# Kernel tuning notes

Measured on AMD Instinct MI355X. Metric: run time of the kernel, lower is better.

Reference implementation:

```python
"""Hybrid chunk-causal streaming-encoder trunk (interleaved token mixers).

Layer i uses token mixer (i mod 3): 0 = differential attention (NoPE, block-causal
chunk mask), 1 = S5 grouped complex-diagonal state space (ZOH, associative scan, GLU),
2 = multi-scale retention (chunkwise recurrent, rotary, per-head decay).
Every layer: x += mixer(rmsnorm(x)); x += sqrelu_mlp(rmsnorm(x)). Final rmsnorm.

Input  x: (BATCH, SEQ, D_MODEL) float32
Output  : (BATCH, SEQ, D_MODEL)
"""
import math
import jax, jax.numpy as jnp
from jax import lax

D_MODEL = 2048
BATCH = 4
SEQ = 4096
DEPTH = 4

CHUNK = 64
N_MIXERS = 3
EPS = 1e-6
DA_HEAD_DIM = 128
DA_HEADS = D_MODEL // (2 * DA_HEAD_DIM)
DA_VALUE_DIM = 2 * DA_HEAD_DIM
Q_BLOCK = 128
S5_GROUP = 16
S5_GROUPS = D_MODEL // S5_GROUP
S5_STATE = 64
S5_DT_MIN = 0.001
S5_DT_MAX = 0.1
RET_QK_DIM = 256
RET_HEADS = D_MODEL // RET_QK_DIM
RET_V_DIM = 2 * RET_QK_DIM
ROPE_BASE = 10000.0
D_FF = 4 * D_MODEL
N_A = (DEPTH + N_MIXERS - 1) // N_MIXERS
N_B = (DEPTH + N_MIXERS - 2) // N_MIXERS
N_C = DEPTH // N_MIXERS


F32 = jnp.float32


def rmsnorm(x, g):
    xf = x.astype(F32)
    y = xf * lax.rsqrt(jnp.mean(xf * xf, axis=-1, keepdims=True) + EPS)
    return (y * g.astype(F32)).astype(x.dtype)


def rotary(t, pos):
    half = t.shape[-1] // 2
    inv = 1.0 / (ROPE_BASE ** jnp.linspace(0.0, 1.0, half, dtype=F32))
    ang = pos[:, None] * inv[None, :]
    cos = jnp.cos(ang)[None, :, None, :]
    sin = jnp.sin(ang)[None, :, None, :]
    t1, t2 = t[..., :half], t[..., half:]
    return jnp.concatenate([t1 * cos - t2 * sin, t1 * sin + t2 * cos], axis=-1)


def diff_attention(h, w_in, lam_p, subln_g, w_out, lambda_init):
    B, S, D = h.shape
    q, k, v = jnp.split(h @ w_in, 3, axis=-1)
    q = q.reshape(B, S, DA_HEADS, 2, DA_HEAD_DIM).astype(F32) * DA_HEAD_DIM ** -0.5
    k = k.reshape(B, S, DA_HEADS, 2, DA_HEAD_DIM).astype(F32)
    v = v.reshape(B, S, DA_HEADS, DA_VALUE_DIM).astype(F32)
    lp = lam_p.astype(F32)
    lam = jnp.exp(jnp.sum(lp[0] * lp[1])) - jnp.exp(jnp.sum(lp[2] * lp[3])) + lambda_init
    n_blk = S // Q_BLOCK
    k_chunk = jnp.arange(S) // CHUNK
    q_blocks = q.reshape(B, n_blk, Q_BLOCK, DA_HEADS, 2, DA_HEAD_DIM).swapaxes(0, 1)

    def block(args):
        qb, bi = args
        q_chunk = (bi * Q_BLOCK + jnp.arange(Q_BLOCK)) // CHUNK
        mask = k_chunk[None, :] <= q_chunk[:, None]
        s = jnp.einsum('bqhtd,bkhtd->bhtqk', qb, k)
        p = jax.nn.softmax(jnp.where(mask, s, -jnp.inf), axis=-1)
        pd = p[:, :, 0] - lam * p[:, :, 1]
        return jnp.einsum('bhqk,bkhe->bqhe', pd, v)

    o = lax.map(block, (q_blocks, jnp.arange(n_blk)))
    o = o.swapaxes(0, 1).reshape(B, S, DA_HEADS, DA_VALUE_DIM)
    o = o * lax.rsqrt(jnp.mean(o * o, axis=-1, keepdims=True) + EPS)
    o = o * subln_g.astype(F32) * (1.0 - lambda_init)
    return o.reshape(B, S, D).astype(h.dtype) @ w_out


def _scan_combine(first, second):
    a1r, a1i, b1r, b1i = first
    a2r, a2i, b2r, b2i = second
    ar = a2r * a1r - a2i * a1i
    ai = a2r * a1i + a2i * a1r
    br = a2r * b1r - a2i * b1i + b2r
    bi = a2r * b1i + a2i * b1r + b2i
    return (ar, ai, br, bi)


def s5_mixer(h, a_re, a_im, log_dt, b_re, b_im, c_re, c_im, d_skip, w_glu):
    B, S, D = h.shape
    lam_re = a_re.astype(F32)
    lam_im = a_im.astype(F32)
    dt = jnp.exp(log_dt.astype(F32))[:, None]
    mag = jnp.exp(lam_re * dt)
    ab_re = mag * jnp.cos(lam_im * dt)
    ab_im = mag * jnp.sin(lam_im * dt)
    den = lam_re * lam_re + lam_im * lam_im
    nr, ni = ab_re - 1.0, ab_im
    coef_re = (nr * lam_re + ni * lam_im) / den
    coef_im = (ni * lam_re - nr * lam_im) / den
    br, bim = b_re.astype(F32), b_im.astype(F32)
    bb_re = coef_re[..., None] * br - coef_im[..., None] * bim
    bb_im = coef_re[..., None] * bim + coef_im[..., None] * br
    cr, ci = c_re.astype(F32), c_im.astype(F32)
    a_seq_re = jnp.broadcast_to(ab_re, (S, S5_GROUPS, S5_STATE))
    a_seq_im = jnp.broadcast_to(ab_im, (S, S5_GROUPS, S5_STATE))
    u = h.astype(F32).reshape(B, S, S5_GROUPS, S5_GROUP)

    def per_sequence(u_s):
        bu_re = jnp.einsum('sgc,gpc->sgp', u_s, bb_re)
        bu_im = jnp.einsum('sgc,gpc->sgp', u_s, bb_im)
        _, _, x_re, x_im = lax.associative_scan(
            _scan_combine, (a_seq_re, a_seq_im, bu_re, bu_im), axis=0)
        return jnp.einsum('sgp,gcp->sgc', x_re, cr) - jnp.einsum('sgp,gcp->sgc', x_im, ci)

    y = lax.map(per_sequence, u).reshape(B, S, D)
    y = y + d_skip.astype(F32) * h.astype(F32)
    g = jax.nn.gelu(y).astype(h.dtype)
    val, gate = jnp.split(g @ w_glu, 2, axis=-1)
    return val * jax.nn.sigmoid(gate)


def retention_mixer(h, w_in, w_out):
    B, S, D = h.shape
    proj = h @ w_in
    q, k, v, g = jnp.split(proj, [D, 2 * D, 4 * D], axis=-1)
    pos = jnp.arange(S, dtype=F32)
    q = rotary(q.reshape(B, S, RET_HEADS, RET_QK_DIM).astype(F32), pos)
    k = rotary(k.reshape(B, S, RET_HEADS, RET_QK_DIM).astype(F32), pos) * RET_QK_DIM ** -0.5
    v = v.reshape(B, S, RET_HEADS, RET_V_DIM).astype(F32)
    log_gamma = jnp.log(1.0 - jnp.exp2(-5.0 - jnp.arange(RET_HEADS, dtype=F32)))
    idx = jnp.arange(CHUNK, dtype=F32)
    intra_decay = jnp.exp(log_gamma[:, None, None] * jnp.abs(idx[:, None] - idx[None, :]))
    q_decay = jnp.exp(log_gamma[None, :] * (idx[:, None] + 1.0))
    k_decay = jnp.exp(log_gamma[None, :] * (CHUNK - 1.0 - idx[:, None]))
    chunk_decay = jnp.exp(log_gamma * CHUNK)
    n_ch = S // CHUNK

    def to_chunks(t):
        return t.reshape(B, n_ch, CHUNK, *t.shape[2:]).swapaxes(0, 1)

    def step(R, inp):
        qc, kc, vc = inp
        s = jnp.einsum('bnhd,bmhd->bhnm', qc, kc) * intra_decay
        o = jnp.einsum('bhnm,bmhe->bnhe', s, vc)
        o = o + jnp.einsum('bnhd,bhde->bnhe', qc * q_decay[..., None], R)
        R = R * chunk_decay[None, :, None, None] + jnp.einsum(
            'bmhd,bmhe->bhde', kc * k_decay[..., None], vc)
        return R, o

    R0 = jnp.zeros((B, RET_HEADS, RET_QK_DIM, RET_V_DIM), F32)
    _, o = lax.scan(step, R0, (to_chunks(q), to_chunks(k), to_chunks(v)))
    o = o.swapaxes(0, 1).reshape(B, S, RET_HEADS, RET_V_DIM)
    o = o * lax.rsqrt(jnp.mean(o * o, axis=-1, keepdims=True) + EPS)
    o = (jax.nn.silu(g.astype(F32)) * o.reshape(B, S, RET_HEADS * RET_V_DIM)).astype(h.dtype)
    return o @ w_out


def sqrelu_mlp(h, w1, w2):
    a = jax.nn.relu(h @ w1)
    return (a * a) @ w2


def setup_inputs(seed: int = 0) -> dict:
    key = jax.random.key(seed)
    ks = jax.random.split(key, 24)
    D = D_MODEL

    def w(k, shape, fan_in):
        return jax.random.normal(k, shape, F32) * fan_in ** -0.5

    def gain(k, shape):
        return 1.0 + 0.02 * jax.random.normal(k, shape, F32)

    G, P, C = S5_GROUPS, S5_STATE, S5_GROUP
    return {
        "x": jax.random.normal(ks[0], (BATCH, SEQ, D), F32),
        "norm_mix": gain(ks[1], (DEPTH, D)),
        "norm_mlp": gain(ks[2], (DEPTH, D)),
        "norm_final": gain(ks[3], (D,)),
        "a_w_in": w(ks[4], (N_A, D, 3 * D), D),
        "a_lambda": 0.1 * jax.random.normal(ks[5], (N_A, 4, DA_HEAD_DIM), F32),
        "a_subln": gain(ks[6], (N_A, DA_VALUE_DIM)),
        "a_w_out": w(ks[7], (N_A, D, D), D),
        "b_a_re": -0.5 + 0.01 * jax.random.normal(ks[8], (N_B, G, P), F32),
        "b_a_im": jnp.pi * jnp.arange(P, dtype=F32)[None, None, :]
                  + 0.01 * jax.random.normal(ks[9], (N_B, G, P), F32),
        "b_log_dt": jax.random.uniform(ks[10], (N_B, G), F32,
                                       math.log(S5_DT_MIN), math.log(S5_DT_MAX)),
        "b_b_re": w(ks[11], (N_B, G, P, C), 2 * C),
        "b_b_im": w(ks[12], (N_B, G, P, C), 2 * C),
        "b_c_re": w(ks[13], (N_B, G, C, P), 2 * P),
        "b_c_im": w(ks[14], (N_B, G, C, P), 2 * P),
        "b_d": jax.random.normal(ks[15], (N_B, D), F32),
        "b_w_glu": w(ks[16], (N_B, D, 2 * D), D),
        "c_w_in": w(ks[17], (N_C, D, 6 * D), D),
        "c_w_out": w(ks[18], (N_C, 2 * D, D), 2 * D),
        "mlp_w1": w(ks[19], (DEPTH, D, D_FF), D),
        "mlp_w2": w(ks[20], (DEPTH, D_FF, D), D_FF),
    }


def reference(x, norm_mix, norm_mlp, norm_final, a_w_in, a_lambda, a_subln, a_w_out,
              b_a_re, b_a_im, b_log_dt, b_b_re, b_b_im, b_c_re, b_c_im, b_d, b_w_glu,
              c_w_in, c_w_out, mlp_w1, mlp_w2):
    for i in range(DEPTH):
        kind = i % N_MIXERS
        j = i // N_MIXERS
        h = rmsnorm(x, norm_mix[i])
        if kind == 0:
            lambda_init = 0.8 - 0.6 * math.exp(-0.3 * i)
            mix = diff_attention(h, a_w_in[j], a_lambda[j], a_subln[j], a_w_out[j], lambda_init)
        elif kind == 1:
            mix = s5_mixer(h, b_a_re[j], b_a_im[j], b_log_dt[j], b_b_re[j], b_b_im[j],
                           b_c_re[j], b_c_im[j], b_d[j], b_w_glu[j])
        else:
            mix = retention_mixer(h, c_w_in[j], c_w_out[j])
        x = x + mix
        x = x + sqrelu_mlp(rmsnorm(x, norm_mlp[i]), mlp_w1[i], mlp_w2[i])
    return rmsnorm(x, norm_final)
```

## Files before the change

### kernel.hip

```cpp
#include <hip/hip_runtime.h>
#include <hip/hip_cooperative_groups.h>
#include <cstdio>
#include <cstdint>
namespace cg = cooperative_groups;

#define LAS __attribute__((address_space(3)))
typedef unsigned short bf16_t;
typedef short bf16x8 __attribute__((ext_vector_type(8)));
typedef short s16x4 __attribute__((ext_vector_type(4)));
typedef float f32x4 __attribute__((ext_vector_type(4)));
typedef float f32x2 __attribute__((ext_vector_type(2)));
typedef float f32x16 __attribute__((ext_vector_type(16)));
typedef unsigned u32x4 __attribute__((ext_vector_type(4)));
typedef unsigned u32x2 __attribute__((ext_vector_type(2)));

constexpr int T_ = 16384, D_ = 2048, S_ = 4096;
constexpr float EPS_ = 1e-6f;
constexpr int LDS_BYTES = 156672;

constexpr size_t SZ_A_IN = 6144ull * 2048 * 2, SZ_A_OUT = 2048ull * 2048 * 2, SZ_W1 = 8192ull * 2048 * 2;
constexpr size_t OFF_WT_A_IN = 0;
constexpr size_t OFF_WT_A_OUT = OFF_WT_A_IN + 2 * SZ_A_IN;
constexpr size_t OFF_WT_GLU = OFF_WT_A_OUT + 2 * SZ_A_OUT;
constexpr size_t OFF_WT_C_IN = OFF_WT_GLU + 4096ull * 2048 * 2;
constexpr size_t OFF_WT_C_OUT = OFF_WT_C_IN + 12288ull * 2048 * 2;
constexpr size_t OFF_WT_W1 = OFF_WT_C_OUT + 2048ull * 4096 * 2;
constexpr size_t OFF_WT_W2 = OFF_WT_W1 + 4 * SZ_W1;
constexpr size_t OFF_XB = OFF_WT_W2 + 4 * SZ_W1;
constexpr size_t OFF_BIG = OFF_XB + (size_t)T_ * D_ * 2;
constexpr size_t OFF_OA = OFF_BIG + (size_t)T_ * 12288 * 2;
constexpr size_t OFF_SS = OFF_OA + (size_t)T_ * 4096 * 2;
constexpr size_t OFF_RSSQ = OFF_SS + 9ull * T_ * 4;
constexpr size_t OFF_ROT = OFF_RSSQ + (size_t)T_ * 8 * 4;
constexpr size_t OFF_S5B = OFF_ROT + 4096ull * 128 * 8;
constexpr size_t OFF_S5C = OFF_S5B + 128ull * 128 * 16 * 2;
constexpr size_t OFF_S5AB = OFF_S5C + 128ull * 16 * 128 * 2;
constexpr size_t WS_END = OFF_S5AB + 128ull * 64 * 8;
constexpr size_t OFF_SSP = WS_END;
constexpr size_t OFF_RSQP = OFF_SSP + 9ull * 32 * T_ * 4;
constexpr size_t OFF_RSFIN = OFF_RSQP + 8ull * T_ * 8 * 4;
constexpr size_t OFF_BAR = OFF_RSFIN + (size_t)T_ * 4;
constexpr size_t OFF_PAR = OFF_BAR + 256;
constexpr int PAR_GMIX = 0, PAR_NFINAL = 2048, PAR_LAM = 4096, PAR_SUBLN = 5120, PAR_BD = 5632, PAR_N = 7680;
constexpr size_t WS_NEED = OFF_PAR + PAR_N * 4;
constexpr size_t OFF_ATT_SCR = OFF_BIG + (size_t)T_ * 6144 * 2;

struct Params {
    const float* x; const float* norm_mix; const float* norm_mlp; const float* norm_final;
    const float* a_w_in; const float* a_lambda; const float* a_subln; const float* a_w_out;
    const float* b_a_re; const float* b_a_im; const float* b_log_dt; const float* b_b_re; const float* b_b_im;
    const float* b_c_re; const float* b_c_im; const float* b_d; const float* b_w_glu;
    const float* c_w_in; const float* c_w_out; const float* mlp_w1; const float* mlp_w2;
    float* out; unsigned char* ws;
};

__device__ __forceinline__ unsigned cvt_pk_bf16(float lo, float hi) { unsigned r; asm volatile("v_cvt_pk_bf16_f32 %0, %1, %2" : "=v"(r) : "v"(lo), "v"(hi)); return r; }
__device__ __forceinline__ float bf2f(unsigned short b) { return __uint_as_float(((unsigned)b) << 16); }
__device__ __forceinline__ float bflo(unsigned w) { return __uint_as_float(w << 16); }
__device__ __forceinline__ float bfhi(unsigned w) { return __uint_as_float(w & 0xffff0000u); }
__device__ __forceinline__ unsigned short f2bf(float f) { return (unsigned short)(cvt_pk_bf16(f, 0.f) & 0xffffu); }

__device__ __forceinline__ int otid() { int t = threadIdx.x; asm volatile("" : "+v"(t)); return t; }
__device__ __forceinline__ int obid() { int t = blockIdx.x; asm volatile("" : "+s"(t)); return t; }

namespace pg8 {
constexpr int BM = 256, BK = 64, HALF = 128, HTB = HALF * BK * 2, STAGE_BYTES = 8 * HTB, NXCD = 8, WGM = 8;
__device__ __forceinline__ int lds_byte(int r, int c) { const int st = (r >> 4) * 2 + (c >> 5), rr = r & 15, cc = c & 31, ob = rr * 64 + cc * 2; return st * 1024 + (ob ^ (((ob >> 9) & 1) << 5)); }
__device__ __forceinline__ void stage_rc(int b, int& R, int& C) { const int st = b / 1024, sb = b % 1024, swz = sb ^ (((sb >> 9) & 1) << 5); R = (st >> 1) * 16 + swz / 64; C = (st & 1) * 32 + (swz % 64) / 2; }
struct Unit { int pm, pn; };
struct Gemm { const bf16_t* A; const bf16_t* Bt; int M, N, K; };
struct StaticOrder {
    int nM, nN, nwg, G, c;
    __device__ void init(int M, int N, int G_, int c_) { nM = M / BM; nN = N / BM; nwg = nM * nN; G = G_; c = c_; }
    __device__ bool next(int i, Unit& u) const {
        const long L = (long)i * G + c; if (L >= nwg) return false;
        int wgid = (int)L; { const int q = nwg / NXCD, r = nwg % NXCD, xcd = wgid % NXCD, off = wgid / NXCD; wgid = (xcd < r ? xcd * (q + 1) : r * (q + 1) + (xcd - r) * q) + off; }
        const int nig = WGM * nN, gid = wgid / nig, fm = gid * WGM, gsz = (nM - fm) < WGM ? (nM - fm) : WGM;
        u.pm = fm + ((wgid % nig) % gsz); u.pn = (wgid % nig) / gsz; return true;
    }
};

#define GAS __attribute__((address_space(1)))
struct EpiBf {
    bf16_t* O; int ldc; const float* ss; int mode; const f32x2* rot;
    __device__ __forceinline__ void operator()(const f32x4 (&acc)[2][2][4][2], const Unit& u, int wr, int wc, int fr, int fq) const {
        const int row0 = u.pm * BM + wr * 64 + fr, colt = u.pn * BM + wc * 32 + 8 * fq;
        int sub = 0;
        if (mode == 1) sub = 1;
        else if (mode == 2) { sub = u.pn < 8 ? 2 : (u.pn < 16 ? 3 : (u.pn < 32 ? 0 : 4)); }
        const GAS float* ssg = (const GAS float*)ss + (size_t)(fq * 8) * T_ + row0;
        float rs8[8];
#pragma unroll
        for (int r = 0; r < 8; ++r) { float a = 0.f;
#pragma unroll
            for (int sl = 0; sl < 8; ++sl) a += ssg[(size_t)sl * T_ + (r >> 2) * HALF + (r & 3) * 16];
            rs8[r] = a; }
#pragma unroll
        for (int r = 0; r < 8; ++r) { float a = rs8[r]; a += __shfl_xor(a, 16); a += __shfl_xor(a, 32); rs8[r] = rsqrtf(a * (1.0f / D_) + EPS_); }
        GAS bf16_t* Og = (GAS bf16_t*)O;
        if (sub == 2 || sub == 3) {
            const GAS f32x2* rotg = (const GAS f32x2*)rot + wc * 32 + 8 * fq;
#pragma unroll
            for (int ai = 0; ai < 2; ++ai) {
                f32x2 cs[4][2][4];
#pragma unroll
                for (int m = 0; m < 4; ++m) { const int row = row0 + ai * HALF + m * 16; const GAS f32x2* rp = rotg + (size_t)(row & (S_ - 1)) * 128;
#pragma unroll
                    for (int n = 0; n < 2; ++n)
#pragma unroll
                        for (int j = 0; j < 4; ++j) cs[m][n][j] = rp[n * 4 + j]; }
#pragma unroll
                for (int m = 0; m < 4; ++m) { const int row = row0 + ai * HALF + m * 16;
                    float ksc = rs8[ai * 4 + m];
                    if (sub == 3) { const float lgam = logf(1.0f - exp2f(-5.0f - (float)(u.pn - 8))); ksc *= 0.0625f * __expf(lgam * (float)(63 - (row & 63))); }
                    GAS bf16_t* rowp = Og + (size_t)row * ldc + colt;
                    u32x4 w1, w2;
#pragma unroll
                    for (int n = 0; n < 2; ++n) {
                        const f32x4 t1 = acc[ai][0][m][n] * ksc, t2 = acc[ai][1][m][n] * ksc;
                        f32x4 o1, o2;
#pragma unroll
                        for (int j = 0; j < 4; ++j) { const f32x2 c2 = cs[m][n][j]; o1[j] = t1[j] * c2.x - t2[j] * c2.y; o2[j] = t1[j] * c2.y + t2[j] * c2.x; }
                        w1[2 * n] = cvt_pk_bf16(o1[0], o1[1]); w1[2 * n + 1] = cvt_pk_bf16(o1[2], o1[3]); w2[2 * n] = cvt_pk_bf16(o2[0], o2[1]); w2[2 * n + 1] = cvt_pk_bf16(o2[2], o2[3]);
                    }
                    *(GAS u32x4*)(rowp) = w1; *(GAS u32x4*)(rowp + HALF) = w2;
                }
            }
        } else {
#pragma unroll
            for (int ai = 0; ai < 2; ++ai)
#pragma unroll
                for (int m = 0; m < 4; ++m) {
                    const int row = row0 + ai * HALF + m * 16;
                    const float rs = rs8[ai * 4 + m];
                    GAS bf16_t* rowp = Og + (size_t)row * ldc + colt;
#pragma unroll
                    for (int bj = 0; bj < 2; ++bj) {
                        u32x4 w;
#pragma unroll
                        for (int n = 0; n < 2; ++n) {
                            f32x4 v = acc[ai][bj][m][n] * rs;
                            if (sub == 1) {
#pragma unroll
                                for (int j = 0; j < 4; ++j) { const float r = fmaxf(v[j], 0.f); v[j] = r * r; }
                            } else if (sub == 4) {
#pragma unroll
                                for (int j = 0; j < 4; ++j) v[j] = v[j] / (1.0f + __expf(-v[j]));
                            }
                            w[2 * n] = cvt_pk_bf16(v[0], v[1]); w[2 * n + 1] = cvt_pk_bf16(v[2], v[3]);
                        }
                        *(GAS u32x4*)(rowp + bj * HALF) = w;
                    }
                }
        }
    }
};
struct EpiRes {
    const float* xin; float* xout; bf16_t* xb; float* ssn; int glu;
    __device__ __forceinline__ void operator()(const f32x4 (&acc)[2][2][4][2], const Unit& u, int wr, int wc, int fr, int fq) const {
        const int row0 = u.pm * BM + wr * 64 + fr;
        const GAS float* xi = (const GAS float*)xin; GAS float* xo = (GAS float*)xout; GAS bf16_t* xbg = (GAS bf16_t*)xb; GAS float* ssg = (GAS float*)ssn;
        if (glu) {
            const size_t cb = (size_t)u.pn * HALF + wc * 32 + 8 * fq;
#pragma unroll
            for (int ai = 0; ai < 2; ++ai) {
                f32x4 xv[4][2];
#pragma unroll
                for (int m = 0; m < 4; ++m)
#pragma unroll
                    for (int n = 0; n < 2; ++n) xv[m][n] = *(const GAS f32x4*)(xi + (size_t)(row0 + ai * HALF + m * 16) * D_ + cb + n * 4);
#pragma unroll
                for (int m = 0; m < 4; ++m) {
                    const int row = row0 + ai * HALF + m * 16; const size_t off = (size_t)row * D_ + cb;
                    float sq = 0.f; u32x4 w;
#pragma unroll
                    for (int n = 0; n < 2; ++n) {
                        const f32x4 va = acc[ai][0][m][n], ga = acc[ai][1][m][n];
                        f32x4 x4 = xv[m][n];
#pragma unroll
                        for (int j = 0; j < 4; ++j) { x4[j] += va[j] / (1.0f + __expf(-ga[j])); sq += x4[j] * x4[j]; }
                        *(GAS f32x4*)(xo + off + n * 4) = x4;
                        w[2 * n] = cvt_pk_bf16(x4[0], x4[1]); w[2 * n + 1] = cvt_pk_bf16(x4[2], x4[3]);
                    }
                    *(GAS u32x4*)(xbg + off) = w;
                    sq += __shfl_xor(sq, 16); sq += __shfl_xor(sq, 32);
                    if (fq == 0) atomicAdd((float*)ssn + (size_t)((u.pn >> 1) * 4 + wc) * T_ + row, sq);
                }
            }
        } else {
            const size_t cb = (size_t)u.pn * BM + wc * 32 + 8 * fq;
#pragma unroll
            for (int ai = 0; ai < 2; ++ai) {
                f32x4 xv[4][2][2];
#pragma unroll
                for (int m = 0; m < 4; ++m)
// ... 595 lines not shown
    pg[0] = *(const u32x2*)gsrc; pg[1] = *(const u32x2*)(gsrc + 16);
    for (int ch = 0; ch < 64; ++ch) {
        __syncthreads();
        cg2[0] = pg[0]; cg2[1] = pg[1];
#pragma unroll
        for (int j = 0; j < 4; ++j) {
            *(u32x4*)(Qs + lane * QS + wid * 32 + j * 8) = pq[j];
            *(u32x4*)(Ks + lane * QS + wid * 32 + j * 8) = pk[j];
            const unsigned kw[4] = {pk[j].x, pk[j].y, pk[j].z, pk[j].w};
#pragma unroll
            for (int i = 0; i < 4; ++i) {
                KTs[(wid * 32 + j * 8 + 2 * i) * TS + lane] = (bf16_t)(kw[i] & 0xffffu);
                KTs[(wid * 32 + j * 8 + 2 * i + 1) * TS + lane] = (bf16_t)(kw[i] >> 16);
            }
        }
        { const unsigned vw[4] = {pv.x, pv.y, pv.z, pv.w};
#pragma unroll
          for (int i = 0; i < 4; ++i) { VTs[(wid * 8 + 2 * i) * TS + lane] = (bf16_t)(vw[i] & 0xffffu); VTs[(wid * 8 + 2 * i + 1) * TS + lane] = (bf16_t)(vw[i] >> 16); } }
#pragma unroll
        for (int ei = 0; ei < 4; ++ei)
#pragma unroll
            for (int di = 0; di < 2; ++di) { u32x2 w; w.x = cvt_pk_bf16(R[ei][di][0], R[ei][di][1]); w.y = cvt_pk_bf16(R[ei][di][2], R[ei][di][3]);
                *(u32x2*)(RTs + (16 * ei + fr) * QS + wid * 32 + 16 * di + 4 * fq) = w; }
        if (ch + 1 < 64) {
            const size_t adv = (size_t)(ch + 1) * 64 * 12288;
#pragma unroll
            for (int j = 0; j < 4; ++j) { pq[j] = *(const u32x4*)(qsrc + adv + j * 8); pk[j] = *(const u32x4*)(ksrc + adv + j * 8); }
            pv = *(const u32x4*)(vsrc + adv);
            pg[0] = *(const u32x2*)(gsrc + adv); pg[1] = *(const u32x2*)(gsrc + adv + 16);
        }
        __syncthreads();
        {
            f32x4 sacc[2] = {{0.f, 0.f, 0.f, 0.f}, {0.f, 0.f, 0.f, 0.f}};
#pragma unroll
            for (int ks = 0; ks < 8; ++ks) {
                const bf16x8 af = *(const bf16x8*)(Qs + (16 * mi + fr) * QS + ks * 32 + fq * 8);
#pragma unroll
                for (int t = 0; t < 2; ++t) { const bf16x8 bf = *(const bf16x8*)(Ks + (16 * (ni0 + t) + fr) * QS + ks * 32 + fq * 8);
                    sacc[t] = __builtin_amdgcn_mfma_f32_16x16x32_bf16(bf, af, sacc[t], 0, 0, 0); }
            }
#pragma unroll
            for (int t = 0; t < 2; ++t) { u32x2 w; w.x = cvt_pk_bf16(sacc[t][0] * idec[t][0], sacc[t][1] * idec[t][1]); w.y = cvt_pk_bf16(sacc[t][2] * idec[t][2], sacc[t][3] * idec[t][3]);
                *(u32x2*)(Ss + (16 * mi + fr) * TS + 16 * (ni0 + t) + 4 * fq) = w; }
        }
        __syncthreads();
        {
            f32x4 oi[2] = {{0.f, 0.f, 0.f, 0.f}, {0.f, 0.f, 0.f, 0.f}}, oc[2] = {{0.f, 0.f, 0.f, 0.f}, {0.f, 0.f, 0.f, 0.f}};
#pragma unroll
            for (int ks = 0; ks < 2; ++ks) {
                const bf16x8 af = *(const bf16x8*)(Ss + (16 * mi + fr) * TS + ks * 32 + fq * 8);
#pragma unroll
                for (int t = 0; t < 2; ++t) { const bf16x8 bf = *(const bf16x8*)(VTs + (16 * (ni0 + t) + fr) * TS + ks * 32 + fq * 8);
                    oi[t] = __builtin_amdgcn_mfma_f32_16x16x32_bf16(bf, af, oi[t], 0, 0, 0); }
            }
#pragma unroll
            for (int ks = 0; ks < 8; ++ks) {
                const bf16x8 af = *(const bf16x8*)(Qs + (16 * mi + fr) * QS + ks * 32 + fq * 8);
#pragma unroll
                for (int t = 0; t < 2; ++t) { const bf16x8 bf = *(const bf16x8*)(RTs + (16 * (ni0 + t) + fr) * QS + ks * 32 + fq * 8);
                    oc[t] = __builtin_amdgcn_mfma_f32_16x16x32_bf16(bf, af, oc[t], 0, 0, 0); }
            }
            const size_t tok = tokb + (size_t)ch * 64 + 16 * mi + fr;
            float sq = 0.f;
#pragma unroll
            for (int t = 0; t < 2; ++t) {
                const int e = sl * 64 + 16 * (ni0 + t) + 4 * fq;
                const u32x2 gw = cg2[t];
                f32x4 ov = oi[t] + oc[t] * qdec;
                sq += ov[0] * ov[0] + ov[1] * ov[1] + ov[2] * ov[2] + ov[3] * ov[3];
                u32x2 w; w.x = cvt_pk_bf16(ov[0] * bflo(gw.x), ov[1] * bfhi(gw.x)); w.y = cvt_pk_bf16(ov[2] * bflo(gw.y), ov[3] * bfhi(gw.y));
                *(u32x2*)(ao + tok * 4096 + h * 512 + e) = w;
            }
            sq += __shfl_xor(sq, 16); sq += __shfl_xor(sq, 32);
            if (fq == 0) atomicAdd(rssq + (size_t)(sl * 4 + mi) * 0 + (size_t)sl * (T_ * 8) + tok * 8 + h, sq);
        }
#pragma unroll
        for (int ei = 0; ei < 4; ++ei)
#pragma unroll
            for (int di = 0; di < 2; ++di) R[ei][di] *= cdec;
#pragma unroll
        for (int ks = 0; ks < 2; ++ks) {
            bf16x8 bfk[2];
#pragma unroll
            for (int di = 0; di < 2; ++di) bfk[di] = *(const bf16x8*)(KTs + (wid * 32 + 16 * di + fr) * TS + ks * 32 + fq * 8);
#pragma unroll
            for (int ei = 0; ei < 4; ++ei) { const bf16x8 af = *(const bf16x8*)(VTs + (16 * ei + fr) * TS + ks * 32 + fq * 8);
#pragma unroll
                for (int di = 0; di < 2; ++di) R[ei][di] = __builtin_amdgcn_mfma_f32_16x16x32_bf16(bfk[di], af, R[ei][di], 0, 0, 0); }
        }
    }
}

__device__ __forceinline__ void ret2_phase(const Params& p) {
    bf16_t* ao = (bf16_t*)(p.ws + OFF_OA); const float* rssq = (const float*)(p.ws + OFF_RSQP);
    const size_t nvec = (size_t)T_ * 4096 / 8;
    for (size_t i = (size_t)obid() * 512 + otid(); i < nvec; i += (size_t)gridDim.x * 512) {
        const size_t t = i >> 9; const int hh = (int)((i & 511) >> 6);
        float rsum = 0.f;
#pragma unroll
        for (int sl = 0; sl < 8; ++sl) rsum += rssq[(size_t)sl * (T_ * 8) + t * 8 + hh];
        const float rs = rsqrtf(rsum * (1.0f / 512.0f) + EPS_);
        u32x4 w = *(u32x4*)(ao + i * 8);
        w.x = cvt_pk_bf16(bflo(w.x) * rs, bfhi(w.x) * rs); w.y = cvt_pk_bf16(bflo(w.y) * rs, bfhi(w.y) * rs);
        w.z = cvt_pk_bf16(bflo(w.z) * rs, bfhi(w.z) * rs); w.w = cvt_pk_bf16(bflo(w.w) * rs, bfhi(w.w) * rs);
        *(u32x4*)(ao + i * 8) = w;
    }
}

__device__ __forceinline__ void final_phase(const Params& p) {
    const float* ss = (const float*)(p.ws + OFF_SSP) + (size_t)8 * 32 * T_;
    const int tid = otid();
    const f32x4 g = *(const f32x4*)((const float*)(p.ws + OFF_PAR) + PAR_NFINAL + tid * 4);
    for (int row = obid(); row < T_; row += gridDim.x) {
        float ssum = ss[(size_t)(tid & 31) * T_ + row];
#pragma unroll
        for (int o = 16; o > 0; o >>= 1) ssum += __shfl_xor(ssum, o);
        const float rs = rsqrtf(ssum * (1.0f / D_) + EPS_);
        f32x4 v = *(f32x4*)(p.out + (size_t)row * D_ + tid * 4);
        v = v * rs * g;
        *(f32x4*)(p.out + (size_t)row * D_ + tid * 4) = v;
    }
}

enum { OP_PREP = 0, OP_A_IN, OP_ATTN, OP_A_OUT, OP_S5A, OP_S5C, OP_GLU, OP_C_IN, OP_RET, OP_RET2, OP_C_OUT, OP_W1, OP_W2, OP_FINAL };
#ifndef PHMASK
#define PHMASK 0xffff
#endif
#define PHON(b) ((PHMASK >> (b)) & 1)
constexpr int NPH = 23;
__device__ const unsigned char PROG_OP[NPH] = { OP_PREP,
    OP_A_IN, OP_ATTN, OP_A_OUT, OP_W1, OP_W2,
    OP_S5A, OP_S5C, OP_GLU, OP_W1, OP_W2,
    OP_C_IN, OP_RET, OP_RET2, OP_C_OUT, OP_W1, OP_W2,
    OP_A_IN, OP_ATTN, OP_A_OUT, OP_W1, OP_W2,
    OP_FINAL };
__device__ const unsigned char PROG_LAYER[NPH] = { 0, 0, 0, 0, 0, 0, 1, 1, 1, 1, 1, 2, 2, 2, 2, 2, 2, 3, 3, 3, 3, 3, 3 };

struct GemmDesc { unsigned long long a_off, b_off; int N, K, ss_idx, mode; };
#define GD_NONE {0, 0, 0, 0, 0, 0}
#define GD_A_IN(L)  {OFF_XB, OFF_WT_A_IN + (L / 3) * SZ_A_IN, 6144, 2048, 2 * L, 0}
#define GD_A_OUT(L) {OFF_OA, OFF_WT_A_OUT + (L / 3) * SZ_A_OUT, 2048, 2048, 2 * L + 1, 0}
#define GD_W1(L)    {OFF_XB, OFF_WT_W1 + L * SZ_W1, 8192, 2048, 2 * L + 1, 1}
#define GD_W2(L)    {OFF_BIG, OFF_WT_W2 + L * SZ_W1, 2048, 8192, 2 * L + 2, 0}
#define GD_GLU(L)   {OFF_OA, OFF_WT_GLU, 4096, 2048, 2 * L + 1, 1}
#define GD_C_IN(L)  {OFF_XB, OFF_WT_C_IN, 12288, 2048, 2 * L, 2}
#define GD_C_OUT(L) {OFF_OA, OFF_WT_C_OUT, 2048, 4096, 2 * L + 1, 0}
__device__ const GemmDesc GD[NPH] = { GD_NONE,
    GD_A_IN(0ull), GD_NONE, GD_A_OUT(0ull), GD_W1(0ull), GD_W2(0ull),
    GD_NONE, GD_NONE, GD_GLU(1ull), GD_W1(1ull), GD_W2(1ull),
    GD_C_IN(2ull), GD_NONE, GD_NONE, GD_C_OUT(2ull), GD_W1(2ull), GD_W2(2ull),
    GD_A_IN(3ull), GD_NONE, GD_A_OUT(3ull), GD_W1(3ull), GD_W2(3ull),
    GD_NONE };

__device__ __forceinline__ void gsync(cg::grid_group& grid) {
    asm volatile("s_waitcnt vmcnt(0) lgkmcnt(0)" ::: "memory");
    grid.sync();
    __builtin_amdgcn_fence(__ATOMIC_ACQUIRE, "agent");
    asm volatile("s_waitcnt vmcnt(0) lgkmcnt(0)" ::: "memory");
}

__global__ void __launch_bounds__(512, 2) fwd_megakernel(Params p, int ph_lo, int ph_hi) {
    extern __shared__ __attribute__((aligned(16))) unsigned char shm[];
    cg::grid_group grid = cg::this_grid();
#ifndef DUPMASK
#define DUPMASK 0
#endif
    if (PHON(0) && ph_lo == 0) {
#pragma unroll 1
        for (int rp_ = 0; rp_ < ((DUPMASK & 1) ? 2 : 1); ++rp_) { prep_phase(p, shm); if (ph_hi > 1) gsync(grid); } }
    for (int ph = (ph_lo < 1 ? 1 : ph_lo); ph < ph_hi; ++ph) {
        const int op = PROG_OP[ph], L = PROG_LAYER[ph];
        const int nrep_ = ((DUPMASK >> op) & 1) ? 2 : 1;
#pragma unroll 1
        for (int rp_ = 0; rp_ < nrep_; ++rp_) {
        unsigned char* ws = p.ws; asm volatile("" : "+s"(ws));
        float* ssb = (float*)(ws + OFF_SSP);
        if (PHON(1) && (op == OP_A_IN || op == OP_C_IN || op == OP_W1)) {
            const GemmDesc gd = GD[ph];
            pg8::Gemm g; g.A = (const bf16_t*)(ws + gd.a_off); g.Bt = (const bf16_t*)(ws + gd.b_off); g.M = T_; g.N = gd.N; g.K = gd.K;
            pg8::EpiBf E; E.rot = (const f32x2*)(ws + OFF_ROT); E.O = (bf16_t*)(ws + OFF_BIG); E.ldc = gd.N; E.mode = gd.mode; E.ss = ssb + (size_t)gd.ss_idx * 32 * T_;
            pg8::StaticOrder S; S.init(g.M, g.N, (int)gridDim.x, obid());
            pg8::gemm_phase<pg8::EpiBf, pg8::StaticOrder>((LAS unsigned char*)shm, g, S, E);
        } else if (PHON(2) && (op == OP_A_OUT || op == OP_GLU || op == OP_C_OUT || op == OP_W2)) {
            const GemmDesc gd = GD[ph];
            pg8::Gemm g; g.A = (const bf16_t*)(ws + gd.a_off); g.Bt = (const bf16_t*)(ws + gd.b_off); g.M = T_; g.N = gd.N; g.K = gd.K;
            pg8::EpiRes E; E.xout = p.out; E.xb = (bf16_t*)(ws + OFF_XB); E.glu = gd.mode; E.xin = p.out; E.ssn = ssb + (size_t)gd.ss_idx * 32 * T_;
            pg8::StaticOrder S; S.init(g.M, g.N, (int)gridDim.x, obid());
            pg8::gemm_phase<pg8::EpiRes, pg8::StaticOrder>((LAS unsigned char*)shm, g, S, E);
        } else if (PHON(3) && op == OP_ATTN) {
            const float li = 0.8f - 0.6f * expf(-0.3f * (float)L);
            attn_phase(p, L / 3, li, shm);
        } else if (PHON(4) && op == OP_S5A) {
            s5_phase<false>(p, shm);
        } else if (PHON(5) && op == OP_S5C) {
            s5_phase<true>(p, shm);
        } else if (PHON(6) && op == OP_RET) {
            ret_phase(p, shm, (float*)(ws + (rp_ == 0 ? OFF_RSQP : OFF_XB)));
        } else if (PHON(7) && op == OP_RET2) {
            ret2_phase(p);
        } else if (PHON(8) && op == OP_FINAL) {
            final_phase(p);
        }
        if (ph + 1 < ph_hi || rp_ + 1 < nrep_) gsync(grid);
        }
    }
}

extern "C" void kernel_launch(void* const* d_in, const int* in_sizes, int n_in, void* d_out, int out_size, void* d_ws, size_t ws_size, hipStream_t stream) {
    static int grid_blocks = 0;
    if (grid_blocks == 0) {
        if (n_in != 21 || out_size != T_ * D_ || ws_size < WS_NEED) { fprintf(stderr, "kernel_launch: unexpected shapes n_in %d out %d ws %zu (need %zu)\n", n_in, out_size, ws_size, (size_t)WS_NEED); grid_blocks = -1; return; }
        int dev = 0, cus = 0, per_cu = 0;
        hipGetDevice(&dev);
        hipDeviceGetAttribute(&cus, hipDeviceAttributeMultiprocessorCount, dev);
        if (hipFuncSetAttribute((const void*)fwd_megakernel, hipFuncAttributeMaxDynamicSharedMemorySize, LDS_BYTES) != hipSuccess) { fprintf(stderr, "kernel_launch: hipFuncSetAttribute failed\n"); grid_blocks = -1; return; }
        hipOccupancyMaxActiveBlocksPerMultiprocessor(&per_cu, (const void*)fwd_megakernel, 512, LDS_BYTES);
        (void)hipGetLastError();
        if (per_cu < 1) per_cu = 1;
        grid_blocks = cus * 1;
        if (grid_blocks != 256) fprintf(stderr, "kernel_launch: note: %d CUs (kernel tuned for 256)\n", cus);
    }
    if (grid_blocks < 0) return;
    Params p{};
    const float** pp = (const float**)&p;
    for (int i = 0; i < 21; ++i) pp[i] = (const float*)d_in[i];
    p.out = (float*)d_out; p.ws = (unsigned char*)d_ws;
#ifndef DBG_LO
#define DBG_LO 0
#endif
#ifndef DBG_HI
#define DBG_HI NPH
#endif
    int lo = DBG_LO, hi = DBG_HI;
    void* args[] = {&p, &lo, &hi};
    hipError_t e = hipLaunchCooperativeKernel((const void*)fwd_megakernel, dim3(grid_blocks), dim3(512), args, LDS_BYTES, stream);
    if (e != hipSuccess) fprintf(stderr, "cooperative launch failed: %s (grid %d)\n", hipGetErrorString(e), grid_blocks);
}
```

Before: 10.01 ms.

## Replace cooperative grid sync with hierarchical per-XCD atomic barrier

Between phases, the cooperative-groups grid.sync is replaced by a two-level barrier. Blocks first count arrivals within their own XCD, then one representative per XCD arrives at a top-level counter, and the XCD generation flag releases the remaining blocks. Each block registers its XCD at startup, and the barrier words are zeroed with a memset before each launch. The goal is to cut cross-die atomic traffic and grid-sync latency across the many phase boundaries, at the cost of custom spin logic with timeout fallbacks and added memory-ordering risk.

```diff
diff --git a/kernel.hip b/kernel.hip
--- a/kernel.hip
+++ b/kernel.hip
@@ -16,7 +16,8 @@
 
 constexpr int T_ = 16384, D_ = 2048, S_ = 4096;
 constexpr float EPS_ = 1e-6f;
-constexpr int LDS_BYTES = 156672;
+constexpr int LDS_PHASE_BYTES = 156672;
+constexpr int LDS_BYTES = LDS_PHASE_BYTES + 16;
 
 constexpr size_t SZ_A_IN = 6144ull * 2048 * 2, SZ_A_OUT = 2048ull * 2048 * 2, SZ_W1 = 8192ull * 2048 * 2;
 constexpr size_t OFF_WT_A_IN = 0;
@@ -40,7 +41,7 @@
 constexpr size_t OFF_RSQP = OFF_SSP + 9ull * 32 * T_ * 4;
 constexpr size_t OFF_RSFIN = OFF_RSQP + 8ull * T_ * 8 * 4;
 constexpr size_t OFF_BAR = OFF_RSFIN + (size_t)T_ * 4;
-constexpr size_t OFF_PAR = OFF_BAR + 256;
+constexpr size_t OFF_PAR = OFF_BAR + 16384;
 constexpr int PAR_GMIX = 0, PAR_NFINAL = 2048, PAR_LAM = 4096, PAR_SUBLN = 5120, PAR_BD = 5632, PAR_N = 7680;
 constexpr size_t WS_NEED = OFF_PAR + PAR_N * 4;
 constexpr size_t OFF_ATT_SCR = OFF_BIG + (size_t)T_ * 6144 * 2;
@@ -942,7 +943,68 @@
     GD_A_IN(3ull), GD_NONE, GD_A_OUT(3ull), GD_W1(3ull), GD_W2(3ull),
     GD_NONE };
 
-__device__ __forceinline__ void gsync(cg::grid_group& grid) {
+#define XB_TMO      128
+#define XB_XCNT(j)  (256  + 64 * (j))
+#define XB_XSUB(j)  (1280 + 64 * (j))
+#define XB_XGEN(j)  (2304 + 64 * (j))
+#define XB_TOP      3328
+#define XB_TOPGEN   3392
+#define XCD_BAR_WORDS 3456
+#define XB_SPIN_CAP (1u << 22)
+__device__ __forceinline__ unsigned xb_ld(unsigned* p)              { return __hip_atomic_load(p, __ATOMIC_RELAXED, __HIP_MEMORY_SCOPE_AGENT); }
+__device__ __forceinline__ unsigned xb_add(unsigned* p, unsigned v) { return __hip_atomic_fetch_add(p, v, __ATOMIC_RELAXED, __HIP_MEMORY_SCOPE_AGENT); }
+__device__ __forceinline__ unsigned xb_xcc_id() { return (unsigned)__builtin_amdgcn_s_getreg((3 << 11) | 20) & 0xFu; }
+#define XB_SPIN(cond, bar) do { unsigned _sp = 0; while (cond) { __builtin_amdgcn_s_sleep(1); \
+    if ((++_sp & 255u) == 0u) { if (xb_ld(&(bar)[XB_TMO])) break; if (_sp > XB_SPIN_CAP) { atomicAdd(&(bar)[XB_TMO], 1u); break; } } } } while (0)
+struct XcdBarrier { unsigned* bar; unsigned x; volatile LAS unsigned* st; };
+__device__ __forceinline__ XcdBarrier xcd_barrier_post(unsigned* bar, volatile LAS unsigned* st) {
+    XcdBarrier b; b.bar = bar; b.x = xb_xcc_id(); b.st = st;
+    if (threadIdx.x == 0) (void)xb_add(&bar[XB_XCNT(b.x)], 1u);
+    return b;
+}
+__device__ __forceinline__ void xcd_barrier_complete(unsigned* bar, unsigned x, unsigned& nloc, unsigned& nx) {
+    const unsigned G = gridDim.x * gridDim.y * gridDim.z;
+    unsigned sum, cnt, mine, sp = 0u;
+    for (;;) {
+        sum = 0u; cnt = 0u; mine = 0u;
+#pragma unroll
+        for (unsigned j = 0; j < 16; ++j) { const unsigned c = xb_ld(&bar[XB_XCNT(j)]); sum += c; cnt += (c > 0u) ? 1u : 0u; mine = (j == x) ? c : mine; }
+        if (sum == G) break;
+        __builtin_amdgcn_s_sleep(1);
+        if ((++sp & 255u) == 0u) { if (xb_ld(&bar[XB_TMO])) break; if (sp > XB_SPIN_CAP) { atomicAdd(&bar[XB_TMO], 1u); break; } }
+    }
+    nloc = mine > 0u ? mine : 1u; nx = cnt > 0u ? cnt : 1u;
+}
+__device__ __forceinline__ void xcd_barrier(unsigned char* ws, unsigned char* shm) {
+    XcdBarrier b; b.bar = (unsigned*)(ws + OFF_BAR); b.x = xb_xcc_id(); b.st = (volatile LAS unsigned*)((LAS unsigned char*)shm + LDS_PHASE_BYTES);
+    asm volatile("s_waitcnt vmcnt(0) lgkmcnt(0)" ::: "memory");
+    __syncthreads();
+    if (threadIdx.x == 0) {
+        unsigned* bar = b.bar;
+        __builtin_amdgcn_s_waitcnt(0);
+        unsigned nloc = b.st[0], nx = b.st[1];
+        if (nloc == 0u) { xcd_barrier_complete(bar, b.x, nloc, nx); b.st[0] = nloc; b.st[1] = nx; }
+        const unsigned old = xb_add(&bar[XB_XSUB(b.x)], 1u);
+        const unsigned gen = old / nloc;
+        if (old + 1u == (gen + 1u) * nloc) {
+            __builtin_amdgcn_fence(__ATOMIC_RELEASE, "agent");
+            asm volatile("s_waitcnt vmcnt(0)" ::: "memory");
+            const unsigned og = xb_add(&bar[XB_TOP], 1u);
+            const unsigned tg = og / nx;
+            if (og + 1u == (tg + 1u) * nx) xb_add(&bar[XB_TOPGEN], 1u);
+            else XB_SPIN(xb_ld(&bar[XB_TOPGEN]) == tg, bar);
+            __builtin_amdgcn_fence(__ATOMIC_ACQUIRE, "agent");
+            xb_add(&bar[XB_XGEN(b.x)], 1u);
+            asm volatile("s_waitcnt vmcnt(0)" ::: "memory");
+        } else {
+            XB_SPIN(xb_ld(&bar[XB_XGEN(b.x)]) == gen, bar);
+            __builtin_amdgcn_fence(__ATOMIC_ACQUIRE, "agent");
+            asm volatile("s_waitcnt vmcnt(0)" ::: "memory");
+        }
+    }
+    __syncthreads();
+}
+__device__ __forceinline__ void gsync_cg(cg::grid_group& grid) {
     asm volatile("s_waitcnt vmcnt(0) lgkmcnt(0)" ::: "memory");
     grid.sync();
     __builtin_amdgcn_fence(__ATOMIC_ACQUIRE, "agent");
@@ -952,12 +1014,16 @@
 __global__ void __launch_bounds__(512, 2) fwd_megakernel(Params p, int ph_lo, int ph_hi) {
     extern __shared__ __attribute__((aligned(16))) unsigned char shm[];
     cg::grid_group grid = cg::this_grid();
+    volatile LAS unsigned* xst = (volatile LAS unsigned*)((LAS unsigned char*)shm + LDS_PHASE_BYTES);
+    if (threadIdx.x == 0) { xst[0] = 0u; xst[1] = 0u; }
+    __syncthreads();
+    (void)xcd_barrier_post((unsigned*)(p.ws + OFF_BAR), xst);
 #ifndef DUPMASK
 #define DUPMASK 0
 #endif
     if (PHON(0) && ph_lo == 0) {
 #pragma unroll 1
-        for (int rp_ = 0; rp_ < ((DUPMASK & 1) ? 2 : 1); ++rp_) { prep_phase(p, shm); if (ph_hi > 1) gsync(grid); } }
+        for (int rp_ = 0; rp_ < ((DUPMASK & 1) ? 2 : 1); ++rp_) { prep_phase(p, shm); if (ph_hi > 1) gsync_cg(grid); } }
     for (int ph = (ph_lo < 1 ? 1 : ph_lo); ph < ph_hi; ++ph) {
         const int op = PROG_OP[ph], L = PROG_LAYER[ph];
         const int nrep_ = ((DUPMASK >> op) & 1) ? 2 : 1;
@@ -991,7 +1057,7 @@
         } else if (PHON(8) && op == OP_FINAL) {
             final_phase(p);
         }
-        if (ph + 1 < ph_hi || rp_ + 1 < nrep_) gsync(grid);
+        if (ph + 1 < ph_hi || rp_ + 1 < nrep_) xcd_barrier(ws, shm);
         }
     }
 }
@@ -1011,6 +1077,7 @@
         if (grid_blocks != 256) fprintf(stderr, "kernel_launch: note: %d CUs (kernel tuned for 256)\n", cus);
     }
     if (grid_blocks < 0) return;
+    (void)hipMemsetAsync((unsigned char*)d_ws + OFF_BAR, 0, XCD_BAR_WORDS * 4, stream);
     Params p{};
     const float** pp = (const float**)&p;
     for (int i = 0; i < 21; ++i) pp[i] = (const float*)d_in[i];
```

New measurement: 9.548 ms. 4.6% less time.
